# Kernel tuning notes

Hardware: AMD Instinct MI355X
Metric: run time of the kernel (lower is better)

The kernel has to match this reference:

```python
import jax, jax.numpy as jnp
from jax import lax

D_MODEL = 1024
BATCH = 8
SEQ = 2048
DEPTH = 1
DEC_BATCH = 128
DEC_SEQ = 4

A_HEAD = 64
A_HEADS = 8
A_WIDTH = A_HEADS * A_HEAD
A_RANK_W = 64
A_RANK_A = 64
A_RANK_G = 128
A_PROJ = 3 * A_WIDTH + A_RANK_W + A_RANK_A + A_RANK_G
A_LNX_EPS = 64e-5
B_HEADS = 4
B_HEAD = 128
B_WIDTH = B_HEADS * B_HEAD
CONV_K = 4
CONV_CH = 3 * B_WIDTH
B_PROJ = CONV_CH + 2 * B_HEADS + B_WIDTH
DELTA_CHUNK = 64
GATE_COLS = 2 * D_MODEL
IN_COLS = A_PROJ + B_PROJ + GATE_COLS
D_FF = 2816
RMS_EPS = 1e-6


F32 = jnp.float32


def _rms(x, w):
    x32 = x.astype(F32)
    y = x32 * lax.rsqrt(jnp.mean(x32 * x32, axis=-1, keepdims=True) + RMS_EPS) * w.astype(F32)
    return y.astype(x.dtype)


def _swiglu(x, wg, wu, wd):
    return (jax.nn.silu(x @ wg) * (x @ wu)) @ wd


def _l2norm(t):
    return t * lax.rsqrt(jnp.sum(t * t, axis=-1, keepdims=True) + 1e-6)


def _rwkv7(pa, s_shift, s_state, mu, w0, w2, a0, a2, g2, k_k, k_a, r_k, lnx_w, lnx_b):
    Bn, T, _ = pa.shape
    pa32 = pa.astype(F32)
    prev = jnp.concatenate([s_shift.astype(F32)[:, None], pa32[:, :-1]], axis=1)
    pm = pa32 + (prev - pa32) * mu.astype(F32)
    splits = (A_WIDTH, A_WIDTH + A_RANK_W, 2 * A_WIDTH + A_RANK_W,
              3 * A_WIDTH + A_RANK_W, 3 * A_WIDTH + A_RANK_W + A_RANK_A)
    r, wd, k, v, ad, gd = jnp.split(pm, splits, axis=-1)
    w_log = -jax.nn.softplus(-(w0.astype(F32) + jnp.tanh(wd) @ w2.astype(F32))) - 0.5
    decay = jnp.exp(-jnp.exp(w_log))
    a = jax.nn.sigmoid(a0.astype(F32) + ad @ a2.astype(F32))
    g = jax.nn.sigmoid(gd) @ g2.astype(F32)
    hs = lambda t: t.reshape(Bn, T, A_HEADS, A_HEAD)
    kk = hs(k * k_k.astype(F32))
    kk = kk / jnp.maximum(jnp.sqrt(jnp.sum(kk * kk, axis=-1, keepdims=True)), 1e-12)
    k = k * (1.0 + (a - 1.0) * k_a.astype(F32))
    r_h, k_h, v_h, a_h, d_h = hs(r), hs(k), hs(v), hs(a), hs(decay)

    def step(S, inp):
        r_t, d_t, k_t, v_t, kk_t, a_t = inp
        sa = jnp.einsum('bhvk,bhk->bhv', S, -kk_t)
        S = (S * d_t[:, :, None, :] + sa[..., None] * (kk_t * a_t)[:, :, None, :]
             + v_t[..., None] * k_t[:, :, None, :])
        return S, jnp.einsum('bhvk,bhk->bhv', S, r_t)

    xs = tuple(jnp.moveaxis(t, 1, 0) for t in (r_h, d_h, k_h, v_h, kk, a_h))
    S_fin, o = lax.scan(step, s_state.astype(F32), xs)
    o = jnp.moveaxis(o, 0, 1)
    mean = jnp.mean(o, axis=-1, keepdims=True)
    var = jnp.mean(jnp.square(o - mean), axis=-1, keepdims=True)
    o = ((o - mean) * lax.rsqrt(var + A_LNX_EPS)).reshape(Bn, T, A_WIDTH) * lnx_w.astype(F32) + lnx_b.astype(F32)
    bonus = jnp.sum(r_h * k_h * r_k.astype(F32), axis=-1, keepdims=True) * v_h
    o = (o + bonus.reshape(Bn, T, A_WIDTH)) * g
    return o, S_fin, pa32[:, -1]


def _chunked_gated_delta(q, k, v, beta, g, S0):
    Bn, T, H, DK = q.shape
    DV = v.shape[-1]
    C = min(DELTA_CHUNK, T)
    n = -(-T // C)
    pad = n * C - T

    def blk(t):
        t = jnp.pad(t, [(0, 0), (0, pad)] + [(0, 0)] * (t.ndim - 2))
        t = t.reshape((Bn, n, C) + t.shape[2:])
        return jnp.moveaxis(t, 3, 1)

    q, k, v, beta, g = blk(q), blk(k), blk(v), blk(beta), blk(g)
    gc = jnp.cumsum(g, axis=-1)
    idx = jnp.arange(C)
    incl = idx[:, None] >= idx[None, :]
    strict = idx[:, None] > idx[None, :]
    diff = gc[..., :, None] - gc[..., None, :]
    decay_mat = jnp.where(incl, jnp.exp(jnp.where(incl, diff, 0.0)), 0.0)
    kb = k * beta[..., None]
    A = jnp.where(strict, jnp.einsum('bhnik,bhnjk->bhnij', kb, k) * decay_mat, 0.0)
    M = A + jnp.eye(C, dtype=A.dtype)
    rhs = jnp.concatenate([v * beta[..., None], kb * jnp.exp(gc)[..., None]], axis=-1)
    sol = lax.linalg.triangular_solve(M, rhs, left_side=True, lower=True, unit_diagonal=True)
    u_c, w_c = sol[..., :DV], sol[..., DV:]
    qk = jnp.einsum('bhnik,bhnjk->bhnij', q, k) * decay_mat
    q_dec = q * jnp.exp(gc)[..., None]
    k_dec = k * jnp.exp(gc[..., -1:] - gc)[..., None]
    g_last = jnp.exp(gc[..., -1])

    def step(S, inp):
        u_t, w_t, qk_t, qd_t, kd_t, gl_t = inp
        v_new = u_t - jnp.einsum('bhck,bhkv->bhcv', w_t, S)
        o = jnp.einsum('bhck,bhkv->bhcv', qd_t, S) + jnp.einsum('bhij,bhjv->bhiv', qk_t, v_new)
        S = S * gl_t[..., None, None] + jnp.einsum('bhck,bhcv->bhkv', kd_t, v_new)
        return S, o

    xs = tuple(jnp.moveaxis(t, 2, 0) for t in (u_c, w_c, qk, q_dec, k_dec, g_last))
    S_fin, o = lax.scan(step, S0, xs)
    o = jnp.transpose(o, (1, 0, 3, 2, 4)).reshape(Bn, n * C, H, DV)[:, :T]
    return o, S_fin


def _gated_delta_branch(pb, s_conv, s_state, conv_w, A_log, dt_bias, norm_w):
    Bn, T, _ = pb.shape
    pb = pb.astype(F32)
    qkv = pb[..., :CONV_CH]
    a_in = pb[..., CONV_CH:CONV_CH + B_HEADS]
    b_in = pb[..., CONV_CH + B_HEADS:CONV_CH + 2 * B_HEADS]
    z = pb[..., CONV_CH + 2 * B_HEADS:]
    xp = jnp.concatenate([s_conv.astype(F32), qkv], axis=1)
    cw = conv_w.astype(F32)
    conv = sum(xp[:, i:i + T] * cw[i] for i in range(CONV_K))
    conv = jax.nn.silu(conv)
    new_conv = xp[:, T:]
    q, k, v = jnp.split(conv, 3, axis=-1)
    hs = lambda t: t.reshape(Bn, T, B_HEADS, B_HEAD)
    q = _l2norm(hs(q)) * (B_HEAD ** -0.5)
    k = _l2norm(hs(k))
    v = hs(v)
    beta = jax.nn.sigmoid(b_in)
    g = -jnp.exp(A_log.astype(F32)) * jax.nn.softplus(a_in + dt_bias.astype(F32))
    o, S_fin = _chunked_gated_delta(q, k, v, beta, g, s_state.astype(F32))
    o = o * lax.rsqrt(jnp.mean(o * o, axis=-1, keepdims=True) + RMS_EPS) * norm_w.astype(F32)
    o = o * jax.nn.silu(hs(z))
    return o.reshape(Bn, T, B_WIDTH), S_fin, new_conv


def _layer(x, s_rwkv, s_shift, s_delta, s_conv,
           ffn1_norm, ffn1_w_gate, ffn1_w_up, ffn1_w_down, mix_norm, w_in,
           rwkv_mu, rwkv_w0, rwkv_w2, rwkv_a0, rwkv_a2, rwkv_g2, rwkv_k_k, rwkv_k_a, rwkv_r_k,
           rwkv_lnx_w, rwkv_lnx_b, gdn_conv_w, gdn_A_log, gdn_dt_bias, gdn_norm_w,
           proj_a, proj_b, w_out, ffn2_norm, ffn2_w_gate, ffn2_w_up, ffn2_w_down):
    dt = x.dtype
    h = x + 0.5 * _swiglu(_rms(x, ffn1_norm), ffn1_w_gate, ffn1_w_up, ffn1_w_down)
    u = _rms(h, mix_norm)
    P = u @ w_in
    pa = P[..., :A_PROJ]
    pb = P[..., A_PROJ:A_PROJ + B_PROJ]
    gate_a = P[..., A_PROJ + B_PROJ:A_PROJ + B_PROJ + D_MODEL]
    gate_b = P[..., A_PROJ + B_PROJ + D_MODEL:]
    oa, rwkv_new, shift_new = _rwkv7(pa, s_shift, s_rwkv, rwkv_mu, rwkv_w0, rwkv_w2, rwkv_a0, rwkv_a2,
                                     rwkv_g2, rwkv_k_k, rwkv_k_a, rwkv_r_k, rwkv_lnx_w, rwkv_lnx_b)
    ob, delta_new, conv_new = _gated_delta_branch(pb, s_conv, s_delta, gdn_conv_w, gdn_A_log,
                                                  gdn_dt_bias, gdn_norm_w)
    merged = (jax.nn.sigmoid(gate_a) * (oa.astype(dt) @ proj_a)
              + jax.nn.sigmoid(gate_b) * (ob.astype(dt) @ proj_b))
    h = h + merged @ w_out
    h = h + 0.5 * _swiglu(_rms(h, ffn2_norm), ffn2_w_gate, ffn2_w_up, ffn2_w_down)
    return h, rwkv_new, shift_new, delta_new, conv_new


def setup_inputs(seed: int = 0) -> dict:
    key = jax.random.key(seed)
    ks = iter(jax.random.split(key, 48))
    L, D = DEPTH, D_MODEL

    def nrm(shape, scale):
        return jax.random.normal(next(ks), shape, F32) * scale

    inp = {}
    inp['x_prompt'] = nrm((BATCH, SEQ, D), 1.0)
    inp['x_sample'] = nrm((DEC_BATCH, DEC_SEQ, D), 1.0)
    inp['state_rwkv'] = nrm((L, DEC_BATCH, A_HEADS, A_HEAD, A_HEAD), 0.5)
    inp['state_rwkv_shift'] = nrm((L, DEC_BATCH, A_PROJ), 1.0)
    inp['state_delta'] = nrm((L, DEC_BATCH, B_HEADS, B_HEAD, B_HEAD), 0.1)
    inp['state_conv'] = nrm((L, DEC_BATCH, CONV_K - 1, CONV_CH), 1.0)
    inp['ffn1_norm'] = 1.0 + nrm((L, D), 0.05)
    inp['ffn1_w_gate'] = nrm((L, D, D_FF), D ** -0.5)
    inp['ffn1_w_up'] = nrm((L, D, D_FF), D ** -0.5)
    inp['ffn1_w_down'] = nrm((L, D_FF, D), D_FF ** -0.5)
    inp['mix_norm'] = 1.0 + nrm((L, D), 0.05)
    inp['w_in'] = nrm((L, D, IN_COLS), D ** -0.5)
    inp['rwkv_mu'] = jax.random.uniform(next(ks), (L, A_PROJ), F32)
    inp['rwkv_w0'] = -0.5 + nrm((L, A_WIDTH), 0.5)
    inp['rwkv_w2'] = nrm((L, A_RANK_W, A_WIDTH), A_RANK_W ** -0.5)
    inp['rwkv_a0'] = nrm((L, A_WIDTH), 0.1)
    inp['rwkv_a2'] = nrm((L, A_RANK_A, A_WIDTH), A_RANK_A ** -0.5)
    inp['rwkv_g2'] = nrm((L, A_RANK_G, A_WIDTH), A_RANK_G ** -0.5)
    inp['rwkv_k_k'] = 0.85 + nrm((L, A_WIDTH), 0.05)
    inp['rwkv_k_a'] = 1.0 + nrm((L, A_WIDTH), 0.05)
    inp['rwkv_r_k'] = nrm((L, A_HEADS, A_HEAD), 0.1)
    inp['rwkv_lnx_w'] = 1.0 + nrm((L, A_WIDTH), 0.05)
    inp['rwkv_lnx_b'] = nrm((L, A_WIDTH), 0.01)
    inp['gdn_conv_w'] = nrm((L, CONV_K, CONV_CH), CONV_K ** -0.5)
    inp['gdn_A_log'] = jnp.log(jax.random.uniform(next(ks), (L, B_HEADS), F32, 1.0, 16.0))
    inp['gdn_dt_bias'] = nrm((L, B_HEADS), 0.1)
    inp['gdn_norm_w'] = 1.0 + nrm((L, B_HEAD), 0.05)
    inp['proj_a'] = nrm((L, A_WIDTH, D), A_WIDTH ** -0.5)
    inp['proj_b'] = nrm((L, B_WIDTH, D), B_WIDTH ** -0.5)
    inp['w_out'] = nrm((L, D, D), D ** -0.5)
    inp['ffn2_norm'] = 1.0 + nrm((L, D), 0.05)
    inp['ffn2_w_gate'] = nrm((L, D, D_FF), D ** -0.5)
    inp['ffn2_w_up'] = nrm((L, D, D_FF), D ** -0.5)
    inp['ffn2_w_down'] = nrm((L, D_FF, D), D_FF ** -0.5)
    inp['final_norm'] = 1.0 + nrm((D,), 0.05)
    return inp


def reference(x_prompt, x_sample, state_rwkv, state_rwkv_shift, state_delta, state_conv,
              ffn1_norm, ffn1_w_gate, ffn1_w_up, ffn1_w_down, mix_norm, w_in,
              rwkv_mu, rwkv_w0, rwkv_w2, rwkv_a0, rwkv_a2, rwkv_g2, rwkv_k_k, rwkv_k_a, rwkv_r_k,
              rwkv_lnx_w, rwkv_lnx_b, gdn_conv_w, gdn_A_log, gdn_dt_bias, gdn_norm_w,
              proj_a, proj_b, w_out, ffn2_norm, ffn2_w_gate, ffn2_w_up, ffn2_w_down, final_norm):
# ... rest of the reference not shown
```

## Files before the change

### kernel.hip

```cpp
#include <hip/hip_runtime.h>
#include <cstdio>
#include <cstdint>

#ifndef MK_N_LAUNCHES
#define MK_N_LAUNCHES 1
#endif

#ifndef PROBE_SCAN2
#define PROBE_SCAN2 0
#endif
#ifndef PROBE_MODE
#define PROBE_MODE 0
#endif
#ifndef PROBE_LREP
#define PROBE_LREP -1
#endif
#ifndef PROBE_NX
#define PROBE_NX 4
#endif
#ifndef PROBE_REP
#define PROBE_REP -1
#endif
#define LAS __attribute__((address_space(3)))
#define GAS __attribute__((address_space(1)))
// ... 563 lines not shown
    for (int i = gt; i < NB_P * APROJ; i += NGT) { const int bb = i / APROJ, cc = i % APROJ; a->out[O_SHIFT_P + i] = h2f(PAQ[(size_t)(bb * SEQ + SEQ - 1) * PAQ_W + cc]); }
    for (int i = gt; i < NB_S * APROJ; i += NGT) { const int bb = i / APROJ, cc = i % APROJ; a->out[O_SHIFT_S + i] = h2f(PAQ[(size_t)(MP + bb * TS + TS - 1) * PAQ_W + cc]); }
    for (int i = gt; i < NB_P * 3 * CONVCH; i += NGT) { const int bb = i / (3 * CONVCH), r = (i / CONVCH) % 3, cc = i % CONVCH; a->out[O_CONV_P + i] = h2f(PAQ[(size_t)(bb * SEQ + SEQ - 3 + r) * PAQ_W + C_Q + cc]); }
    for (int i = gt; i < NB_S * 3 * CONVCH; i += NGT) { const int bb = i / (3 * CONVCH), r = (i / CONVCH) % 3, cc = i % CONVCH; a->out[O_CONV_S + i] = h2f(PAQ[(size_t)(MP + bb * TS + 1 + r) * PAQ_W + C_Q + cc]); }
}

constexpr int NBLK_P = SEQ / 16, NBLK = NBLK_P + 4;
constexpr int RX_BYTES = 8192, RY_BYTES = 17408, GY_BYTES = 10752;
constexpr int ROPS_BYTES = 17664, RG_BYTES = 3584;
constexpr int R_X = 0, R_Y = R_X + 2 * RX_BYTES, R_OPS = R_Y + 3 * RY_BYTES, R_G = R_OPS + 3 * ROPS_BYTES, G_Y = 0;
static_assert(R_G + 2 * RG_BYTES <= RING_BYTES && G_Y + 2 * GY_BYTES <= RING_BYTES, "scan LDS");

__device__ __forceinline__ int blk_row0(int j, int b, int sgrp) { return (j < NBLK_P) ? b * SEQ + 16 * j : MP + 16 * (4 * sgrp + (j - NBLK_P)); }
#define WG_BAR() do { asm volatile("s_waitcnt lgkmcnt(0)" ::: "memory"); __builtin_amdgcn_s_barrier(); asm volatile("" ::: "memory"); } while (0)

struct RwkvPre { u32x2 cr, cw, ck, ca, pr, pw, pk, pa; };
struct RwkvOps { u32x2 r, d, k, q, b; unsigned v; };
__device__ __forceinline__ RwkvOps rwkv_ld(const LAS unsigned char* Y, int s, int kq, int vi) {
    RwkvOps o; const LAS unsigned char* p = Y + s * 128 + kq * 8;
    o.r = *(const LAS u32x2*)(p); o.d = *(const LAS u32x2*)(p + 2048); o.k = *(const LAS u32x2*)(p + 4096); o.q = *(const LAS u32x2*)(p + 6144); o.b = *(const LAS u32x2*)(p + 8192);
    o.v = *(const LAS unsigned*)(Y + 10240 + s * 128 + vi * 4);
    return o;
}
__device__ __forceinline__ float rwkv_step(h2& S0, h2& S1, const RwkvOps& p) {
    float sa = __builtin_amdgcn_fdot2(S0, u2h(p.q.x), 0.f, false); sa = __builtin_amdgcn_fdot2(S1, u2h(p.q.y), sa, false);
    sa = -row_sum16(sa);
    const h2 sah = bc2(sa), vv = u2h(p.v);
    S0 = __builtin_elementwise_fma(S0, u2h(p.d.x), __builtin_elementwise_fma(vv, u2h(p.k.x), sah * u2h(p.b.x)));
    S1 = __builtin_elementwise_fma(S1, u2h(p.d.y), __builtin_elementwise_fma(vv, u2h(p.k.y), sah * u2h(p.b.y)));
    float o = __builtin_amdgcn_fdot2(S0, u2h(p.r.x), 0.f, false); o = __builtin_amdgcn_fdot2(S1, u2h(p.r.y), o, false);
    return row_sum16(o);
}

__device__ __forceinline__ void rwkv_role(KArgs a, Frame& F, int c, int mode) {
    const bool do_stage = (mode != 6), do_scan = (mode != 5), do_write = (mode < 3);
    const bool do_c1 = (mode != 8), do_c2 = (mode != 8 && mode != 9), do_cons = (mode != 8 && mode != 9 && mode != 10);
    const int w = F.wave, lane = F.lane;
    const int b = c >> 4, h = (c >> 1) & 7, half = c & 1;
    const h16* PAQ = (const h16*)(a->ws + WS_PAQ); h16* OB = (h16*)(a->ws + WS_PAQ) + C_Q; float* bon = (float*)(a->ws + WS_BON);
    const float* mu = a->in[12];
    LAS unsigned char* lds = F.lds;
    const int tsl = lane >> 4, kq = lane & 15;
    const int rwA = w & 3;
    const f32x4 mu_r = *(const f32x4*)(mu + C_R + h * 64 + 4 * kq), mu_w = *(const f32x4*)(mu + C_WD + 4 * kq), mu_k = *(const f32x4*)(mu + C_K + h * 64 + 4 * kq), mu_a = *(const f32x4*)(mu + C_AD + 4 * kq);
    const f32x4 kkw = *(const f32x4*)(a->in[18] + h * 64 + 4 * kq);
    const int o_r = C_R + h * 64 + 4 * kq, o_w = C_WD + 4 * kq, o_k = C_K + h * 64 + 4 * kq, o_a = C_AD + 4 * kq;
    const int sA = 4 * rwA + tsl;
    const int sVv = 2 * w + (lane >> 5), vloc = lane & 31, vcolp = C_V + h * 64 + 32 * half + vloc; const float mu_v = mu[vcolp];
    const int kb = 16 * rwA + kq;
    const float w0b = a->in[13][h * 64 + kb], a0b = a->in[15][h * 64 + kb], kab = a->in[19][h * 64 + kb], rkb = a->in[20][h * 64 + kb];
    f16x8 w2f[2], a2f[2];
    { const h16* w2t = (const h16*)(a->ws + WS_W2T) + (size_t)(h * 64 + kb) * 64 + 8 * tsl; const h16* a2t = (const h16*)(a->ws + WS_A2T) + (size_t)(h * 64 + kb) * 64 + 8 * tsl;
      w2f[0] = *(const f16x8*)w2t; w2f[1] = *(const f16x8*)(w2t + 32); a2f[0] = *(const f16x8*)a2t; a2f[1] = *(const f16x8*)(a2t + 32); }
    const int vi = 4 * w + tsl, vrow = 32 * half + vi;
    h2 S0 = (h2){0, 0}, S1 = (h2){0, 0};
    const int sgrp = b;

#define RW_PREFETCH(j) do { const int row_ = b * SEQ + 16 * (j) + sA; const h16* pc_ = PAQ + (size_t)row_ * PAQ_W; const h16* pp_ = pc_ - (((j) == 0 && sA == 0) ? 0 : PAQ_W); \
        pre.cr = *(const u32x2*)(pc_ + o_r); pre.cw = *(const u32x2*)(pc_ + o_w); pre.ck = *(const u32x2*)(pc_ + o_k); pre.ca = *(const u32x2*)(pc_ + o_a); \
        pre.pr = *(const u32x2*)(pp_ + o_r); pre.pw = *(const u32x2*)(pp_ + o_w); pre.pk = *(const u32x2*)(pp_ + o_k); pre.pa = *(const u32x2*)(pp_ + o_a); } while (0)
#define RW_STAGE_A(j, cr, cw, ck, ca, pr, pw, pk, pa) do { \
        LAS unsigned char* X_ = lds + R_X + ((j) & 1) * RX_BYTES; LAS unsigned char* Y_ = lds + R_Y + ((j) % 3) * RY_BYTES; \
        const f32x4 r_ = cr + (pr - cr) * mu_r, w_ = cw + (pw - cw) * mu_w, k_ = ck + (pk - ck) * mu_k, a_ = ca + (pa - ca) * mu_a; \
        { u32x2 t_; t_.x = pkh(r_.x, r_.y); t_.y = pkh(r_.z, r_.w); *(LAS u32x2*)(Y_ + 0 + sA * 128 + kq * 8) = t_; } \
        { u32x2 t_; t_.x = pkh(ftanh(w_.x), ftanh(w_.y)); t_.y = pkh(ftanh(w_.z), ftanh(w_.w)); *(LAS u32x2*)(X_ + 0 + sA * 128 + kq * 8) = t_; } \
        { u32x2 t_; t_.x = pkh(a_.x, a_.y); t_.y = pkh(a_.z, a_.w); *(LAS u32x2*)(X_ + 2048 + sA * 128 + kq * 8) = t_; } \
        *(LAS f32x4*)(X_ + 4096 + sA * 256 + kq * 16) = k_; \
        const f32x4 kkr_ = k_ * kkw; \
        float ss_ = (kkr_.x * kkr_.x + kkr_.y * kkr_.y) + (kkr_.z * kkr_.z + kkr_.w * kkr_.w); \
        ss_ = row_sum16(ss_); \
        const float inv_ = frcp(fmaxf(__builtin_amdgcn_sqrtf(ss_), 1e-12f)); \
        { const f32x4 kn_ = kkr_ * inv_; u32x2 t_; t_.x = pkh(kn_.x, kn_.y); t_.y = pkh(kn_.z, kn_.w); *(LAS u32x2*)(Y_ + 6144 + sA * 128 + kq * 8) = t_; } } while (0)
#define RW_STAGE_V(j, cv, pv) do { LAS unsigned char* Y_ = lds + R_Y + ((j) % 3) * RY_BYTES; \
        const float vl_ = (cv) + ((pv) - (cv)) * mu_v; *(LAS unsigned*)(Y_ + 10240 + sVv * 128 + vloc * 4) = pkh(vl_, vl_); \
        *(LAS h16*)(Y_ + 16384 + vloc * 32 + sVv * 2) = __builtin_bit_cast(h16, (_Float16)vl_); } while (0)
#define RW_STAGE_B(j) do { \
        LAS unsigned char* X_ = lds + R_X + ((j) & 1) * RX_BYTES; LAS unsigned char* Y_ = lds + R_Y + ((j) % 3) * RY_BYTES; \
        f32x4 wacc_ = (f32x4){0.f, 0.f, 0.f, 0.f}, aacc_ = (f32x4){0.f, 0.f, 0.f, 0.f}; \
        _Pragma("unroll") for (int st_ = 0; st_ < 2; ++st_) { \
            const f16x8 ta_ = *(const LAS f16x8*)(X_ + 0 + kq * 128 + tsl * 16 + st_ * 64); \
            const f16x8 aa_ = *(const LAS f16x8*)(X_ + 2048 + kq * 128 + tsl * 16 + st_ * 64); \
            wacc_ = __builtin_amdgcn_mfma_f32_16x16x32_f16(ta_, w2f[st_], wacc_, 0, 0, 0); \
            aacc_ = __builtin_amdgcn_mfma_f32_16x16x32_f16(aa_, a2f[st_], aacc_, 0, 0, 0); } \
        const int row0_ = blk_row0((j), b, sgrp); \
        _Pragma("unroll") for (int i_ = 0; i_ < 4; ++i_) { \
            const int s_ = 4 * tsl + i_; \
            const float ld_ = -0.60653065971f * fsigmoid(w0b + wacc_[i_]); const float dd_ = fexp(ld_); \
            *(LAS float*)(Y_ + 12288 + s_ * 256 + kb * 4) = ld_; \
            const float av_ = fsigmoid(a0b + aacc_[i_]); \
            const float kr_ = *(const LAS float*)(X_ + 4096 + s_ * 256 + kb * 4); \
            const float kkv_ = h2f(*(const LAS h16*)(Y_ + 6144 + s_ * 128 + kb * 2)); \
            const float rv_ = h2f(*(const LAS h16*)(Y_ + 0 + s_ * 128 + kb * 2)); \
            const float kp_ = kr_ * (1.0f + (av_ - 1.0f) * kab); \
            *(LAS h16*)(Y_ + 2048 + s_ * 128 + kb * 2) = __builtin_bit_cast(h16, (_Float16)dd_); \
            *(LAS h16*)(Y_ + 4096 + s_ * 128 + kb * 2) = __builtin_bit_cast(h16, (_Float16)kp_); \
            *(LAS h16*)(Y_ + 8192 + s_ * 128 + kb * 2) = __builtin_bit_cast(h16, (_Float16)(kkv_ * av_)); \
            const float bp_ = row_sum16(rv_ * kp_ * rkb); \
            if (do_write && half == 0 && kq == 0) bon[(size_t)(row0_ + s_) * 32 + h * 4 + rwA] = bp_; } } while (0)

    {
        constexpr int RAWR = 0, RAWW = 8192, RAWK = 16384, RAWA = 24576, RAWV = 32768, RAW_END = 36864;
        constexpr int TWP = 144, CP = 136;
        constexpr int AO0 = RAW_END, AO_TW = 0, AO_AD = 16 * TWP, AO_R = 32 * TWP, AO_KK = AO_R + 16 * CP, AO_KR = AO_KK + 16 * CP, AO_SLOT = ((AO_KR + 16 * CP + 63) / 64) * 64;
        constexpr int VR0 = AO0 + 2 * AO_SLOT;
        constexpr int TLP = 40;
        constexpr int TL0 = VR0 + 4096, T_AR = 0, T_RR = 64 * TLP, T_BR = 2 * 64 * TLP, T_KR = 3 * 64 * TLP, T_BH = 4 * 64 * TLP, T_KH = 5 * 64 * TLP, T_PM = 6 * 64 * TLP, T_PC = T_PM + 256, TL_SLOT = T_PC + 256;
        constexpr int TFP = 68;
        constexpr int GG0 = TL0 + 3 * TL_SLOT, GG_TF = 0, GG_NK = 16 * TFP, GG_MB = GG_NK + 512, GG_MK = GG_MB + 512, GG_SLOT = ((GG_MK + 512 + 63) / 64) * 64, AM0 = GG0 + 2 * GG_SLOT, RC_END = AM0 + 1024;
        static_assert(RC_END <= RING_BYTES, "rwkv chunk LDS");
        const int n = kq, q = tsl;
        const int wu = __builtin_amdgcn_readfirstlane(w);
        const int bcg = (wu == 6) ? 3 : wu;
        constexpr int NIT = NBLK_P + 3;
        if (wu < 3 || wu == 6) {
            float tri[4], mid[4];
#pragma unroll
            for (int s_ = 0; s_ < 4; ++s_) { tri[s_] = (4 * q + s_ <= n) ? 1.0f : 0.0f; mid[s_] = (4 * q + s_ <= 7) ? 1.0f : 0.0f; }
            const int trp = (4 * q + (n >> 2)) * CP + (16 * bcg + 4 * (n & 3)) * 2;
            const int kb = 16 * bcg + n;
            const float w0b = a->in[13][h * 64 + kb], a0b = a->in[15][h * 64 + kb], kab = a->in[19][h * 64 + kb], rkb = a->in[20][h * 64 + kb];
            f16x8 w2f[2], a2f[2];
            { const h16* w2t = (const h16*)(a->ws + WS_W2T) + (size_t)(h * 64 + kb) * 64 + 8 * q; const h16* a2t = (const h16*)(a->ws + WS_A2T) + (size_t)(h * 64 + kb) * 64 + 8 * q;
              w2f[0] = *(const f16x8*)w2t; w2f[1] = *(const f16x8*)(w2t + 32); a2f[0] = *(const f16x8*)a2t; a2f[1] = *(const f16x8*)(a2t + 32); }
            WG_BAR();
            for (int it = 0; it < NIT; ++it) {
                if (it >= 1 && it - 1 < NBLK_P) {
                    const int jc = it - 1; const LAS unsigned char* AO = lds + AO0 + (jc & 1) * AO_SLOT; LAS unsigned char* P = lds + TL0 + (jc % 3) * TL_SLOT;
                    f32x4 wacc = (f32x4){0.f, 0.f, 0.f, 0.f}, aacc = wacc;
#pragma unroll
                    for (int st = 0; st < 2; ++st) {
                        const f16x8 ta = *(const LAS f16x8*)(AO + AO_TW + n * TWP + q * 16 + st * 64);
                        const f16x8 aa = *(const LAS f16x8*)(AO + AO_AD + n * TWP + q * 16 + st * 64);
// ... 148 lines not shown
                    for (int cw = 0; cw < 2; ++cw) {
                        const f16x4 Vf = __builtin_bit_cast(f16x4, __builtin_amdgcn_ds_read_tr16_b64_v4i16((LAS v4i16_t*)(VR + (4 * q + (n >> 2)) * 64 + (16 * cw + 4 * (n & 3)) * 2)));
                        f16x4 Xp[4];
#pragma unroll
                        for (int t = 0; t < 4; ++t) Xp[t] = cvt4(Xs[cw][t] * pm4[t]);
                        f32x4 Wa = (f32x4){0.f, 0.f, 0.f, 0.f}, Oa = Wa;
#pragma unroll
                        for (int t = 0; t < 4; ++t) { Wa = MFMA16(art[t], Xp[t], Wa); Oa = MFMA16(rrt[t], Xp[t], Oa); }
                        Wa = MFMA16(nkf, Vf, Wa);
                        f32x4 U = (f32x4){0.f, 0.f, 0.f, 0.f};
#pragma unroll
                        for (int s_ = 0; s_ < 4; ++s_) U = __builtin_amdgcn_mfma_f32_16x16x4f32(tf[s_], Wa[s_], U, 0, 0, 0);
                        const f16x4 Ub = cvt4(U);
                        Oa = MFMA16(mbf, Ub, Oa);
                        Oa = MFMA16(mkf, Vf, Oa);
#pragma unroll
                        for (int t = 0; t < 4; ++t) Xs[cw][t] = MFMA16(bht[t], Ub, MFMA16(kht[t], Vf, Xs[cw][t] * pc4[t]));
                        if (do_write) {
#pragma unroll
                            for (int r = 0; r < 4; ++r) OB[(size_t)(b * SEQ + 16 * jc + 4 * q + r) * PAQ_W + h * 64 + 32 * half + 16 * cw + n] = __builtin_bit_cast(h16, (_Float16)Oa[r]);
                        }
                    }
                }
                WG_BAR();
            }
            if (do_write) {
#pragma unroll
                for (int cw = 0; cw < 2; ++cw)
#pragma unroll
                    for (int t = 0; t < 4; ++t) *(f32x4*)(a->out + O_RWKV_P + ((size_t)(b * 8 + h)) * 4096 + (size_t)(32 * half + 16 * cw + n) * 64 + 16 * t + 4 * q) = Xs[cw][t];
            }
        }
    }
    if (!do_write) return;
    for (int it = 0; it < 6; ++it) {
        if (it < 4) {
            const int j = NBLK_P + it, row0 = blk_row0(j, b, sgrp);
            if (w < 4) {
                const int row = row0 + sA; const h16* pc = PAQ + (size_t)row * PAQ_W;
                const f32x4 cr = unpk4(*(const u32x2*)(pc + o_r)), cw = unpk4(*(const u32x2*)(pc + o_w)), ck = unpk4(*(const u32x2*)(pc + o_k)), ca = unpk4(*(const u32x2*)(pc + o_a));
                f32x4 pr, pw, pk, pa;
                if ((sA & 3) == 0) {
                    const float* sp = a->in[3] + (size_t)((row - MP) >> 2) * APROJ;
                    pr = *(const f32x4*)(sp + o_r); pw = *(const f32x4*)(sp + o_w); pk = *(const f32x4*)(sp + o_k); pa = *(const f32x4*)(sp + o_a);
                } else {
                    const h16* pp = pc - PAQ_W;
                    pr = unpk4(*(const u32x2*)(pp + o_r)); pw = unpk4(*(const u32x2*)(pp + o_w)); pk = unpk4(*(const u32x2*)(pp + o_k)); pa = unpk4(*(const u32x2*)(pp + o_a));
                }
                RW_STAGE_A(j, cr, cw, ck, ca, pr, pw, pk, pa);
            }
            { const int row = row0 + sVv; const float cv = h2f(PAQ[(size_t)row * PAQ_W + vcolp]);
              const float pv = ((sVv & 3) == 0) ? a->in[3][(size_t)((row - MP) >> 2) * APROJ + vcolp] : h2f(PAQ[(size_t)(row - 1) * PAQ_W + vcolp]);
              RW_STAGE_V(j, cv, pv); }
        }
        if (w >= 4 && it >= 1 && it - 1 < 4) RW_STAGE_B(NBLK_P + it - 1);
        if (it >= 2) {
            const int j = NBLK_P + it - 2; const int row0 = blk_row0(j, b, sgrp);
            const LAS unsigned char* Y = lds + R_Y + (j % 3) * RY_BYTES;
            const size_t sbase = ((size_t)((row0 - MP) >> 2) * 8 + h) * 4096 + vrow * 64 + 4 * kq;
            f32x4 st[4];
#pragma unroll
            for (int q = 0; q < 4; ++q) st[q] = *(const f32x4*)(a->in[2] + sbase + (size_t)q * 8 * 4096);
            float osave = 0.f;
#pragma unroll
            for (int q = 0; q < 4; ++q) {
                S0 = (h2){(_Float16)st[q].x, (_Float16)st[q].y}; S1 = (h2){(_Float16)st[q].z, (_Float16)st[q].w};
#pragma unroll
// ... 233 lines not shown
                if (it + RD - 1 < NBLK_P) asm volatile("s_waitcnt vmcnt(%0)" :: "n"(5 * (RD - 3)) : "memory"); else asm volatile("s_waitcnt vmcnt(0)" ::: "memory");
                WG_BAR();
            }
#undef GC_DMA
        } else {
            float pa_in = 0.f, pb_in = 0.f;
            WG_BAR();
            for (int it = -1; it <= NBLK_P; ++it) {
                if (it >= 0 && it < NBLK_P && ROLE_ON(3)) {
                    LAS unsigned char* L = lds + (it & 1) * GC_SLOT;
                    GC_LD_AB(it);
                    u32x2 kfr[8], qfr[8];
#pragma unroll
                    for (int t = 0; t < 8; ++t) { kfr[t] = GC_RAWK(it, t); qfr[t] = GC_RAWQ(it, t); }
                    GC_GATES(pa_in, pb_in) (void)egi; (void)bet;
                    f32x4 qk = (f32x4){0.f, 0.f, 0.f, 0.f};
#pragma unroll
                    for (int t = 0; t < 8; ++t) qk = MFMA16(u2q(qfr[t]), u2q(kfr[t]), qk);
#pragma unroll
                    for (int r = 0; r < 4; ++r) { const int i = 4 * q + r; const float gci = __shfl(gc, i + (lane & 48));
                        const float vq = (i >= n) ? qk[r] * fexp(fminf(gci - gc, 0.f)) : 0.f;
                        *(LAS h16*)(L + GC_QKM + i * 32 + n * 2) = __builtin_bit_cast(h16, (_Float16)vq); }
                }
                WG_BAR();
            }
        }
#undef GC_GATES
#undef GC_LD_AB
#undef GC_RAWK
#undef GC_RAWQ
        if (!do_write && mode != 16 && mode != 17) return;
    }
    static_assert(G_Y + 4 * GY_BYTES <= RING_BYTES, "sample LDS");
    float Sn[32];
#define GD_LDS_STATE(jb_) do { const int row0_ = blk_row0(NBLK_P + (jb_), b, sgrp); \
        const float* sp_ = a->in[4] + ((size_t)((row0_ - MP) >> 2) * 4 + hh) * 16384 + (size_t)(8 * kq) * 128 + vcol; \
        _Pragma("unroll") for (int q_ = 0; q_ < 4; ++q_) _Pragma("unroll") for (int i_ = 0; i_ < 8; ++i_) Sn[q_ * 8 + i_] = (mode == 17) ? 0.f : sp_[(size_t)q_ * 4 * 16384 + i_ * 128]; } while (0)
    GD_LDS_STATE(0);
#pragma unroll
    for (int jb = 0; jb < 4; ++jb) {
        LAS unsigned char* Y = lds + G_Y + jb * GY_BYTES;
        const int row0 = blk_row0(NBLK_P + jb, b, sgrp);
        { const u32x4 qv = *(const u32x4*)(QK + (size_t)(row0 + qslot) * D + qkoff); GD_QK(Y, qv); }
        { const int row = row0 + sV, t = sV & 3; float accv = 0.f;
#pragma unroll
          for (int i = 0; i < 4; ++i) { const int tt = t - 3 + i;
              const float xp = h2f(PAQ[(size_t)(row - 3 + i) * PAQ_W + vcolp]);
              const float xs = a->in[5][((size_t)((row - MP) >> 2) * 3 + (tt < 0 ? 3 + tt : 0)) * CONVCH + vch];
              accv += ((tt >= 0) ? xp : xs) * cwv[i]; }
          const float sv = fsilu(accv) * fsigmoid(ab[(size_t)row * 8 + 4 + hh]); *(LAS unsigned*)(Y + 8192 + sV * 128 + vloc * 4) = pkh(sv, sv); }
        { float ain = 0.f, bin = 0.f; if (w == 0 && lane < 16) { ain = ab[(size_t)(row0 + lane) * 8 + hh]; bin = ab[(size_t)(row0 + lane) * 8 + 4 + hh]; } GD_GB(Y, ain, bin); }
    }
    WG_BAR();
#pragma unroll
    for (int jb = 0; jb < 4; ++jb) {
        const int row0 = blk_row0(NBLK_P + jb, b, sgrp);
        const LAS unsigned char* Y = lds + G_Y + jb * GY_BYTES;
        const size_t sbase = ((size_t)((row0 - MP) >> 2) * 4 + hh) * 16384 + (size_t)(8 * kq) * 128 + vcol;
        h2 Sq[4][4];
#pragma unroll
        for (int q = 0; q < 4; ++q)
#pragma unroll
            for (int i = 0; i < 4; ++i) Sq[q][i] = (h2){(_Float16)Sn[q * 8 + 2 * i], (_Float16)Sn[q * 8 + 2 * i + 1]};
        if (jb + 1 < 4) GD_LDS_STATE(jb + 1);
        float osave = 0.f;
#pragma unroll
        for (int q = 0; q < 4; ++q) {
#pragma unroll
            for (int s = 4 * q; s < 4 * q + 4; ++s) { const GdnOps p = gdn_ld(Y, s, kq, vi); const float o = gdn_step(Sq[q], p); osave = (kq == s) ? o : osave; }
            float* so = a->out + O_DELTA_S + sbase + (size_t)q * 4 * 16384;
            if (do_write) {
#pragma unroll
            for (int i = 0; i < 4; ++i) { so[(2 * i) * 128] = (float)Sq[q][i].x; so[(2 * i + 1) * 128] = (float)Sq[q][i].y; } }
        }
        if (do_write || osave == 123.456f) OB[(size_t)(row0 + kq) * PAQ_W + 512 + hh * 128 + vcol] = __builtin_bit_cast(h16, (_Float16)osave);
    }
    WG_BAR();
#undef GD_LDS_STATE
#undef GD_QK
#undef GD_GB
#undef GD_PREFETCH
}

__device__ __forceinline__ void post_phase(KArgs a, Frame& F) {
    const h16* PAQ = (const h16*)(a->ws + WS_PAQ); const h16* Z = (const h16*)(a->ws + WS_Z); const h16* OI = (const h16*)(a->ws + WS_PAQ) + C_Q; h16* OB = (h16*)(a->ws + WS_A); const float* bon = (const float*)(a->ws + WS_BON);
    const float* mu = a->in[12];
    LAS unsigned char* lds = F.lds;
    const int lane = F.lane, w = F.wave, tsl = lane >> 4, n = lane & 15;
    const h16* g2t = (const h16*)(a->ws + WS_G2T);
    for (int blk = F.bx; blk < M / 16; blk += F.G) {
        const int row0 = blk * 16;
        {
            const int tok = F.tid >> 5, c4 = (F.tid & 31) * 4, row = row0 + tok;
            const bool smp = row >= MP; const int t = smp ? ((row - MP) & 3) : (row & (SEQ - 1));
            const f32x4 cg = unpk4(*(const u32x2*)(PAQ + (size_t)row * PAQ_W + C_GD + c4));
            f32x4 pg;
            if (t > 0) pg = unpk4(*(const u32x2*)(PAQ + (size_t)(row - 1) * PAQ_W + C_GD + c4));
            else if (smp) pg = *(const f32x4*)(a->in[3] + (size_t)((row - MP) >> 2) * APROJ + C_GD + c4);
            else pg = (f32x4){0.f, 0.f, 0.f, 0.f};
            const f32x4 m4 = *(const f32x4*)(mu + C_GD + c4);
            const f32x4 g = cg + (pg - cg) * m4;
            u32x2 o; o.x = pkh(fsigmoid(g.x), fsigmoid(g.y)); o.y = pkh(fsigmoid(g.z), fsigmoid(g.w));
            *(LAS u32x2*)(lds + tok * 256 + c4 * 2) = o;
        }
        __syncthreads();
        {
            f32x4 gacc[4];
#pragma unroll
// ... 97 lines not shown
    XcdBarrier bar; bar.bar = (unsigned*)(ws + WS_CTL) + 1024; bar.x = 0; bar.st = nullptr;
    if (MK_N_LAUNCHES == 1) bar = xcd_barrier_post((unsigned*)(ws + WS_CTL) + 1024, MISC + 8);
    const int lo = ka0->ph_lo, hi = ka0->ph_hi;
#ifndef PH_MASK
#define PH_MASK 0xfff
#endif
#define IN(k) (((PH_MASK >> (k)) & 1) && lo <= (k) && (k) < hi)
#define SEAM(k) do { if (IN(k) && IN((k) + 1)) xcd_barrier(bar); } while (0)
    const int c = F.bx;

#define NREP(k) ((PROBE_REP == (k)) ? 2 : 1)
    if (IN(0)) for (int rep_ = 0; rep_ < NREP(0); ++rep_) { KArgs args = ka0; asm volatile("" : "+s"(args)); unsigned char* ws = args->ws; unsigned char* dob = (unsigned char*)args->out; (void)ws; (void)dob; p0_prologue(args, F); } SEAM(0);
    if (IN(1)) for (int rep_ = 0; rep_ < NREP(1); ++rep_) { KArgs args = ka0; asm volatile("" : "+s"(args)); unsigned char* ws = args->ws; unsigned char* dob = (unsigned char*)args->out; (void)ws; (void)dob;
        pg8::Gemm g{(const h16*)(ws + WS_A), (const h16*)(dob + DO_W1UP), D, D}; pg8::StaticOrder S; S.init(M, 5632, F.G, c);
        pg8::EpiSwiglu E{(h16*)(ws + WS_HID), pg8::RowScale{(const float*)(ws + WS_SSQ0), 1}};
        pg8::gemm_phase(F.lds, g, S, E);
    } SEAM(1);
    if (IN(2)) for (int rep_ = 0; rep_ < NREP(2); ++rep_) { KArgs args = ka0; asm volatile("" : "+s"(args)); unsigned char* ws = args->ws; unsigned char* dob = (unsigned char*)args->out; (void)ws; (void)dob;
        pg8::Gemm g{(const h16*)(ws + WS_HID), (const h16*)(dob + DO_W1DN), FF, FF}; pg8::StaticOrder S; S.init(MP, D, F.G, c);
        pg8::EpiResid<true, false, true> E{nullptr, nullptr, MP, (const h16*)(ws + WS_A), nullptr, (h16*)(dob + DO_H1H), (float*)(ws + WS_SSQ1), 0.5f};
        pg8::gemm_phase(F.lds, g, S, E);
        SResid SE{nullptr, (const h16*)(ws + WS_A), nullptr, (h16*)(dob + DO_H1H), (float*)(ws + WS_SSQ1), 0.5f};
        if (c < 256) sample_gemm(F.lds, g.A, FF, g.Bt, FF, SE, c, F.tid);
    } SEAM(2);
    if (IN(3)) for (int rep_ = 0; rep_ < NREP(3); ++rep_) { KArgs args = ka0; asm volatile("" : "+s"(args)); unsigned char* ws = args->ws; unsigned char* dob = (unsigned char*)args->out; (void)ws; (void)dob;
        pg8::Gemm g{(const h16*)(dob + DO_H1H), (const h16*)(dob + DO_WIN), D, D}; pg8::StaticOrder S; S.init(M, NIN, F.G, c);
        pg8::EpiP E{(h16*)(ws + WS_PAQ), (h16*)(ws + WS_Z), (h16*)(ws + WS_GT), pg8::RowScale{(const float*)(ws + WS_SSQ1), 16}};
        pg8::gemm_phase(F.lds, g, S, E);
        ab_gemv(args, F);
    } SEAM(3);
    if (IN(4)) for (int rep_ = 0; rep_ < NREP(4); ++rep_) { KArgs args = ka0; asm volatile("" : "+s"(args)); gdn_prep(args, F); } SEAM(4);
    if (IN(5)) for (int rep_ = 0; rep_ < NREP(5); ++rep_) { KArgs args = ka0; asm volatile("" : "+s"(args)); unsigned char* ws = args->ws; unsigned char* dob = (unsigned char*)args->out; (void)ws; (void)dob;
        const int mode = (MK_N_LAUNCHES == 1) ? 0 : args->pad;
        if (F.G == 256) { if (c < 128) { if (mode == 0 || mode == 1 || mode == 5 || mode == 6 || mode == 8 || mode == 9 || mode == 10) rwkv_role(args, F, c, mode); } else { if (mode == 0 || mode == 2 || mode == 3 || mode == 4 || mode >= 11) gdn_role(args, F, c - 128, mode); if (mode == 0) late_convert(args, F, c - 128, 128); } }
    } SEAM(5);
    if (IN(6)) for (int rep_ = 0; rep_ < NREP(6); ++rep_) { KArgs args = ka0; asm volatile("" : "+s"(args)); unsigned char* ws = args->ws; unsigned char* dob = (unsigned char*)args->out; (void)ws; (void)dob; post_phase(args, F); } SEAM(6);
    if (IN(7)) for (int rep_ = 0; rep_ < NREP(7); ++rep_) { KArgs args = ka0; asm volatile("" : "+s"(args)); unsigned char* ws = args->ws; unsigned char* dob = (unsigned char*)args->out; (void)ws; (void)dob;
        pg8::Gemm g{(const h16*)(ws + WS_A), (const h16*)(ws + WS_WPT), D, D}; pg8::StaticOrder S; S.init(MP, D, F.G, c);
        pg8::EpiMerge E{(const h16*)(ws + WS_GT), (h16*)(ws + WS_MRG), 8};
        pg8::gemm_phase(F.lds, g, S, E);
        SMerge SE{(const h16*)(ws + WS_GT), (h16*)(ws + WS_MRG)};
        if (c < 256) sample_gemm(F.lds, g.A, D, g.Bt, D, SE, c, F.tid);
    } SEAM(7);
    if (IN(8)) for (int rep_ = 0; rep_ < NREP(8); ++rep_) { KArgs args = ka0; asm volatile("" : "+s"(args)); unsigned char* ws = args->ws; unsigned char* dob = (unsigned char*)args->out; (void)ws; (void)dob;
        pg8::Gemm g{(const h16*)(ws + WS_MRG), (const h16*)(ws + WS_WOUTT), D, D}; pg8::StaticOrder S; S.init(MP, D, F.G, c);
        pg8::EpiResid<true, false, true> E{nullptr, nullptr, M, (const h16*)(dob + DO_H1H), nullptr, (h16*)(ws + WS_A), (float*)(ws + WS_SSQ2), 1.0f};
        pg8::gemm_phase(F.lds, g, S, E);
        SResid SE{nullptr, (const h16*)(dob + DO_H1H), nullptr, (h16*)(ws + WS_A), (float*)(ws + WS_SSQ2), 1.0f};
        if (c < 256) sample_gemm(F.lds, g.A, D, g.Bt, D, SE, c, F.tid);
    } SEAM(8);
    if (IN(9)) for (int rep_ = 0; rep_ < NREP(9); ++rep_) { KArgs args = ka0; asm volatile("" : "+s"(args)); unsigned char* ws = args->ws; unsigned char* dob = (unsigned char*)args->out; (void)ws; (void)dob;
        pg8::Gemm g{(const h16*)(ws + WS_A), (const h16*)(ws + WS_W2UP), D, D}; pg8::StaticOrder S; S.init(M, 5632, F.G, c);
        pg8::EpiSwiglu E{(h16*)(ws + WS_HID), pg8::RowScale{(const float*)(ws + WS_SSQ2), 16}};
        pg8::gemm_phase(F.lds, g, S, E);
    } SEAM(9);
    if (IN(10)) for (int rep_ = 0; rep_ < NREP(10); ++rep_) { KArgs args = ka0; asm volatile("" : "+s"(args)); unsigned char* ws = args->ws; unsigned char* dob = (unsigned char*)args->out; (void)ws; (void)dob;
        pg8::Gemm g{(const h16*)(ws + WS_HID), (const h16*)(ws + WS_W2DN), FF, FF}; pg8::StaticOrder S; S.init(MP, D, F.G, c);
        pg8::EpiResid<true, false, true> E{nullptr, nullptr, M, (const h16*)(ws + WS_A), nullptr, (h16*)(ws + WS_H3H), (float*)(ws + WS_SSQ3), 0.5f};
        pg8::gemm_phase(F.lds, g, S, E);
        SResid SE{nullptr, (const h16*)(ws + WS_A), nullptr, (h16*)(ws + WS_H3H), (float*)(ws + WS_SSQ3), 0.5f};
        if (c < 256) sample_gemm(F.lds, g.A, FF, g.Bt, FF, SE, c, F.tid);
    } SEAM(10);
    if (IN(11)) for (int rep_ = 0; rep_ < NREP(11); ++rep_) { KArgs args = ka0; asm volatile("" : "+s"(args)); unsigned char* ws = args->ws; unsigned char* dob = (unsigned char*)args->out; (void)ws; (void)dob; final_norm(args, F); }
#undef IN
#undef SEAM
}

// ... 27 lines not shown
```

Before: 1.252 ms.

## Move RWKV sample-decode tail to GDN blocks and stage delta state via LDS

The RWKV role is split into two parts. The prompt chunk scan stays on the first 128 blocks, and the decode-sample tail now runs on the GDN blocks after gdn_role, before late_convert. This rebalances work across the two block groups in phase 5. Separately, the gated-delta sample state is now loaded and stored as coalesced f32x4 rows and transposed through an LDS image, replacing strided scalar global accesses. The transpose adds extra barriers and LDS traffic per sample block.

```diff
diff --git a/kernel.hip b/kernel.hip
--- a/kernel.hip
+++ b/kernel.hip
@@ -619,7 +619,7 @@
     return row_sum16(o);
 }
 
-__device__ __forceinline__ void rwkv_role(KArgs a, Frame& F, int c, int mode) {
+__device__ __forceinline__ void rwkv_role(KArgs a, Frame& F, int c, int mode, int part) {
     const bool do_stage = (mode != 6), do_scan = (mode != 5), do_write = (mode < 3);
     const bool do_c1 = (mode != 8), do_c2 = (mode != 8 && mode != 9), do_cons = (mode != 8 && mode != 9 && mode != 10);
     const int w = F.wave, lane = F.lane;
@@ -685,6 +685,7 @@
             const float bp_ = row_sum16(rv_ * kp_ * rkb); \
             if (do_write && half == 0 && kq == 0) bon[(size_t)(row0_ + s_) * 32 + h * 4 + rwA] = bp_; } } while (0)
 
+    if (part == 0)
     {
         constexpr int RAWR = 0, RAWW = 8192, RAWK = 16384, RAWA = 24576, RAWV = 32768, RAW_END = 36864;
         constexpr int TWP = 144, CP = 136;
@@ -899,7 +900,7 @@
             }
         }
     }
-    if (!do_write) return;
+    if (!do_write || part == 0) return;
     for (int it = 0; it < 6; ++it) {
         if (it < 4) {
             const int j = NBLK_P + it, row0 = blk_row0(j, b, sgrp);
@@ -1199,10 +1200,12 @@
         if (!do_write && mode != 16 && mode != 17) return;
     }
     static_assert(G_Y + 4 * GY_BYTES <= RING_BYTES, "sample LDS");
-    float Sn[32];
-#define GD_LDS_STATE(jb_) do { const int row0_ = blk_row0(NBLK_P + (jb_), b, sgrp); \
-        const float* sp_ = a->in[4] + ((size_t)((row0_ - MP) >> 2) * 4 + hh) * 16384 + (size_t)(8 * kq) * 128 + vcol; \
-        _Pragma("unroll") for (int q_ = 0; q_ < 4; ++q_) _Pragma("unroll") for (int i_ = 0; i_ < 8; ++i_) Sn[q_ * 8 + i_] = (mode == 17) ? 0.f : sp_[(size_t)q_ * 4 * 16384 + i_ * 128]; } while (0)
+    constexpr int IMG0 = G_Y + 4 * GY_BYTES, IMGP = 272, IMG_SEQ = 32 * IMGP;
+    static_assert(IMG0 + 4 * IMG_SEQ <= RING_BYTES, "sample state image");
+    f32x4 Sn[8];
+    const int ldk = F.tid >> 3, ldc = (F.tid & 7) * 4;
+#define GD_LDS_STATE(jb_) do { const int seq0_ = (blk_row0(NBLK_P + (jb_), b, sgrp) - MP) >> 2; \
+        _Pragma("unroll") for (int p_ = 0; p_ < 8; ++p_) Sn[p_] = *(const f32x4*)(a->in[4] + ((size_t)(seq0_ + (p_ >> 1)) * 4 + hh) * 16384 + (size_t)(64 * (p_ & 1) + ldk) * 128 + 32 * qt + ldc); } while (0)
     GD_LDS_STATE(0);
 #pragma unroll
     for (int jb = 0; jb < 4; ++jb) {
@@ -1223,24 +1226,33 @@
     for (int jb = 0; jb < 4; ++jb) {
         const int row0 = blk_row0(NBLK_P + jb, b, sgrp);
         const LAS unsigned char* Y = lds + G_Y + jb * GY_BYTES;
-        const size_t sbase = ((size_t)((row0 - MP) >> 2) * 4 + hh) * 16384 + (size_t)(8 * kq) * 128 + vcol;
+        const int seq0 = (row0 - MP) >> 2;
+#pragma unroll
+        for (int p = 0; p < 8; ++p)
+#pragma unroll
+            for (int e = 0; e < 4; ++e) *(LAS h16*)(lds + IMG0 + (p >> 1) * IMG_SEQ + (ldc + e) * IMGP + (64 * (p & 1) + ldk) * 2) = __builtin_bit_cast(h16, (_Float16)Sn[p][e]);
+        WG_BAR();
         h2 Sq[4][4];
 #pragma unroll
-        for (int q = 0; q < 4; ++q)
-#pragma unroll
-            for (int i = 0; i < 4; ++i) Sq[q][i] = (h2){(_Float16)Sn[q * 8 + 2 * i], (_Float16)Sn[q * 8 + 2 * i + 1]};
+        for (int q = 0; q < 4; ++q) { const u32x4 v = *(const LAS u32x4*)(lds + IMG0 + q * IMG_SEQ + vi * IMGP + kq * 16); Sq[q][0] = u2h(v.x); Sq[q][1] = u2h(v.y); Sq[q][2] = u2h(v.z); Sq[q][3] = u2h(v.w); }
         if (jb + 1 < 4) GD_LDS_STATE(jb + 1);
         float osave = 0.f;
 #pragma unroll
         for (int q = 0; q < 4; ++q) {
 #pragma unroll
             for (int s = 4 * q; s < 4 * q + 4; ++s) { const GdnOps p = gdn_ld(Y, s, kq, vi); const float o = gdn_step(Sq[q], p); osave = (kq == s) ? o : osave; }
-            float* so = a->out + O_DELTA_S + sbase + (size_t)q * 4 * 16384;
-            if (do_write) {
-#pragma unroll
-            for (int i = 0; i < 4; ++i) { so[(2 * i) * 128] = (float)Sq[q][i].x; so[(2 * i + 1) * 128] = (float)Sq[q][i].y; } }
+            *(LAS u32x4*)(lds + IMG0 + q * IMG_SEQ + vi * IMGP + kq * 16) = (u32x4){__builtin_bit_cast(unsigned, Sq[q][0]), __builtin_bit_cast(unsigned, Sq[q][1]), __builtin_bit_cast(unsigned, Sq[q][2]), __builtin_bit_cast(unsigned, Sq[q][3])};
         }
-        if (do_write || osave == 123.456f) OB[(size_t)(row0 + kq) * PAQ_W + 512 + hh * 128 + vcol] = __builtin_bit_cast(h16, (_Float16)osave);
+        if (do_write) OB[(size_t)(row0 + kq) * PAQ_W + 512 + hh * 128 + vcol] = __builtin_bit_cast(h16, (_Float16)osave);
+        WG_BAR();
+        if (do_write) {
+#pragma unroll
+            for (int p = 0; p < 8; ++p) { f32x4 o;
+#pragma unroll
+                for (int e = 0; e < 4; ++e) o[e] = h2f(*(const LAS h16*)(lds + IMG0 + (p >> 1) * IMG_SEQ + (ldc + e) * IMGP + (64 * (p & 1) + ldk) * 2));
+                *(f32x4*)(a->out + O_DELTA_S + ((size_t)(seq0 + (p >> 1)) * 4 + hh) * 16384 + (size_t)(64 * (p & 1) + ldk) * 128 + 32 * qt + ldc) = o; }
+        }
+        WG_BAR();
     }
     WG_BAR();
 #undef GD_LDS_STATE
@@ -1404,7 +1416,7 @@
     if (IN(4)) for (int rep_ = 0; rep_ < NREP(4); ++rep_) { KArgs args = ka0; asm volatile("" : "+s"(args)); gdn_prep(args, F); } SEAM(4);
     if (IN(5)) for (int rep_ = 0; rep_ < NREP(5); ++rep_) { KArgs args = ka0; asm volatile("" : "+s"(args)); unsigned char* ws = args->ws; unsigned char* dob = (unsigned char*)args->out; (void)ws; (void)dob;
         const int mode = (MK_N_LAUNCHES == 1) ? 0 : args->pad;
-        if (F.G == 256) { if (c < 128) { if (mode == 0 || mode == 1 || mode == 5 || mode == 6 || mode == 8 || mode == 9 || mode == 10) rwkv_role(args, F, c, mode); } else { if (mode == 0 || mode == 2 || mode == 3 || mode == 4 || mode >= 11) gdn_role(args, F, c - 128, mode); if (mode == 0) late_convert(args, F, c - 128, 128); } }
+        if (F.G == 256) { if (c < 128) { if (mode == 0 || mode == 1 || mode == 5 || mode == 6 || mode == 8 || mode == 9 || mode == 10) rwkv_role(args, F, c, mode, 0); } else { if (mode == 0 || mode == 2 || mode == 3 || mode == 4 || mode >= 11) gdn_role(args, F, c - 128, mode); if (mode == 0) { rwkv_role(args, F, c - 128, 0, 1); late_convert(args, F, c - 128, 128); } } }
     } SEAM(5);
     if (IN(6)) for (int rep_ = 0; rep_ < NREP(6); ++rep_) { KArgs args = ka0; asm volatile("" : "+s"(args)); unsigned char* ws = args->ws; unsigned char* dob = (unsigned char*)args->out; (void)ws; (void)dob; post_phase(args, F); } SEAM(6);
     if (IN(7)) for (int rep_ = 0; rep_ < NREP(7); ++rep_) { KArgs args = ka0; asm volatile("" : "+s"(args)); unsigned char* ws = args->ws; unsigned char* dob = (unsigned char*)args->out; (void)ws; (void)dob;
```

After: 1.223 ms. -2.4%, faster.
